# Optimization experiments

Measured on AMD Instinct MI355X. Metric: run time of the kernel, lower is better.

Reference implementation:

```python
"""Hybrid chunk-causal streaming-encoder block (Hymba-style parallel head groups).

Each layer:
  1. RMSNorm -> one combined input projection whose columns are split between
     mixer A (multi-scale causal pooling, 4 channel groups, windows 2/4/8/16)
     and mixer B (chunked spatial-gating unit, 8 head groups with 128x128
     block lower-triangular position-mixing matrices), outputs concatenated
     over head groups -> one output projection -> residual add.
  2. RMSNorm -> 4-head cross-attention into 256 memory tokens -> residual add.
  3. RMSNorm -> dense SwiGLU FFN -> residual add.
Final RMSNorm.

Inputs:  x (BATCH, SEQ, D_MODEL), mem (BATCH, 256, D_MODEL), per-layer weights
         stacked with a leading DEPTH axis.
Output:  (BATCH, SEQ, D_MODEL)
"""
import jax, jax.numpy as jnp
from jax import lax

D_MODEL = 2048
BATCH = 4
SEQ = 4096
DEPTH = 1

CHUNK = 64
N_MEM = 256
EPS = 1e-6
D_MIX = D_MODEL
D_POOL = D_MIX // 2
POOL_WINDOWS = (2, 4, 8, 16)
N_POOL_GROUPS = len(POOL_WINDOWS)
POOL_GROUP_DIM = D_POOL // N_POOL_GROUPS
D_SGU = D_MIX - D_POOL
SGU_BLOCK = 128
N_SGU_HEADS = 8
SGU_HEAD_DIM = D_SGU // N_SGU_HEADS
D_IN = D_POOL + 2 * D_SGU
N_XATTN_HEADS = 4
XATTN_HEAD_DIM = D_MODEL // N_XATTN_HEADS
D_FF = ((8 * D_MODEL // 3 + 255) // 256) * 256


def rmsnorm(x, g):
    x32 = x.astype(jnp.float32)
    y = x32 * lax.rsqrt(jnp.mean(x32 * x32, axis=-1, keepdims=True) + EPS)
    return (y * g.astype(jnp.float32)).astype(x.dtype)


def multiscale_pool(a, pool_w, pool_scale):
    """Mixer A. a: (B, S, D_POOL) -> (B, S, D_POOL).
    Group g: trailing mean over POOL_WINDOWS[g] positions (cumulative-sum form,
    divided by the number of available positions) minus the token itself,
    then a per-group linear map and a per-channel scale."""
    B, S, _ = a.shape
    a32 = a.astype(jnp.float32)
    csum = jnp.cumsum(a32, axis=1)
    pos = jnp.arange(1, S + 1, dtype=jnp.float32)[None, :, None]
    outs = []
    for g, w in enumerate(POOL_WINDOWS):
        sl = slice(g * POOL_GROUP_DIM, (g + 1) * POOL_GROUP_DIM)
        c = csum[..., sl]
        prev = jnp.pad(c, ((0, 0), (w, 0), (0, 0)))[:, :S]
        mean = (c - prev) / jnp.minimum(pos, float(w))
        outs.append(mean - a32[..., sl])
    p = jnp.stack(outs, axis=2).astype(a.dtype)
    y = jnp.einsum('bsgc,gcd->bsgd', p, pool_w)
    return y.reshape(B, S, D_POOL) * pool_scale


def spatial_gating(uv, sgu_norm_g, w_spatial, b_spatial):
    """Mixer B. uv: (B, S, 2*D_SGU) -> (B, S, D_SGU).
    u * (W_s v + b) with W_s a 128x128 position-mixing matrix per head group,
    masked block lower-triangular over CHUNK-sized blocks (chunk-causal)."""
    B, S, _ = uv.shape
    u, v = uv[..., :D_SGU], uv[..., D_SGU:]
    v = rmsnorm(v, sgu_norm_g)
    v = v.reshape(B, S // SGU_BLOCK, SGU_BLOCK, N_SGU_HEADS, SGU_HEAD_DIM)
    t = jnp.arange(SGU_BLOCK)
    mask = (t[None, :] // CHUNK) <= (t[:, None] // CHUNK)
    ws = jnp.where(mask[None], w_spatial, 0.0)
    mixed = jnp.einsum('hts,bnshc->bnthc', ws, v)
    mixed = mixed + b_spatial.T[None, None, :, :, None]
    return u * mixed.reshape(B, S, D_SGU)


def memory_cross_attention(h, m, w_q, w_k, w_v, w_o):
    """h: (B, S, D), m: (B, N_MEM, D) -> (B, S, D)."""
    B, S, _ = h.shape
    M = m.shape[1]
    q = (h @ w_q).reshape(B, S, N_XATTN_HEADS, XATTN_HEAD_DIM)
    k = (m @ w_k).reshape(B, M, N_XATTN_HEADS, XATTN_HEAD_DIM)
    v = (m @ w_v).reshape(B, M, N_XATTN_HEADS, XATTN_HEAD_DIM)
    s = jnp.einsum('bshd,bmhd->bhsm', q, k).astype(jnp.float32) * (XATTN_HEAD_DIM ** -0.5)
    p = jax.nn.softmax(s, axis=-1).astype(v.dtype)
    o = jnp.einsum('bhsm,bmhd->bshd', p, v).reshape(B, S, D_MODEL)
    return o @ w_o


def swiglu(h, w_gate, w_up, w_down):
    return (jax.nn.silu(h @ w_gate) * (h @ w_up)) @ w_down


def setup_inputs(seed: int = 0) -> dict:
    key = jax.random.key(seed)
    ks = jax.random.split(key, 24)
    L = DEPTH
    f32 = jnp.float32

    def nrm(k, shape, scale):
        return jax.random.normal(k, shape, f32) * scale

    def gain(k, shape):
        return 1.0 + 0.02 * jax.random.normal(k, shape, f32)

    return {
        "x": jax.random.normal(ks[0], (BATCH, SEQ, D_MODEL), f32),
        "mem": jax.random.normal(ks[1], (BATCH, N_MEM, D_MODEL), f32),
        "norm_mix_g": gain(ks[2], (L, D_MODEL)),
        "w_in": nrm(ks[3], (L, D_MODEL, D_IN), D_MODEL ** -0.5),
        "pool_w": nrm(ks[4], (L, N_POOL_GROUPS, POOL_GROUP_DIM, POOL_GROUP_DIM), POOL_GROUP_DIM ** -0.5),
        "pool_scale": 1.0 + 0.1 * jax.random.normal(ks[5], (L, D_POOL), f32),
        "sgu_norm_g": gain(ks[6], (L, D_SGU)),
        "w_spatial": nrm(ks[7], (L, N_SGU_HEADS, SGU_BLOCK, SGU_BLOCK), SGU_BLOCK ** -0.5),
        "b_spatial": 1.0 + 0.1 * jax.random.normal(ks[8], (L, N_SGU_HEADS, SGU_BLOCK), f32),
        "w_out": nrm(ks[9], (L, D_MIX, D_MODEL), D_MIX ** -0.5),
        "norm_xattn_g": gain(ks[10], (L, D_MODEL)),
        "norm_mem_g": gain(ks[11], (L, D_MODEL)),
        "w_q": nrm(ks[12], (L, D_MODEL, D_MODEL), D_MODEL ** -0.5),
        "w_k": nrm(ks[13], (L, D_MODEL, D_MODEL), D_MODEL ** -0.5),
        "w_v": nrm(ks[14], (L, D_MODEL, D_MODEL), D_MODEL ** -0.5),
        "w_o": nrm(ks[15], (L, D_MODEL, D_MODEL), D_MODEL ** -0.5),
        "norm_ffn_g": gain(ks[16], (L, D_MODEL)),
        "w_gate": nrm(ks[17], (L, D_MODEL, D_FF), D_MODEL ** -0.5),
        "w_up": nrm(ks[18], (L, D_MODEL, D_FF), D_MODEL ** -0.5),
        "w_down": nrm(ks[19], (L, D_FF, D_MODEL), D_FF ** -0.5),
        "final_norm_g": gain(ks[20], (D_MODEL,)),
    }


def reference(x, mem, norm_mix_g, w_in, pool_w, pool_scale, sgu_norm_g, w_spatial,
              b_spatial, w_out, norm_xattn_g, norm_mem_g, w_q, w_k, w_v, w_o,
              norm_ffn_g, w_gate, w_up, w_down, final_norm_g):
    for l in range(DEPTH):
        h = rmsnorm(x, norm_mix_g[l])
        proj = h @ w_in[l]
        y_pool = multiscale_pool(proj[..., :D_POOL], pool_w[l], pool_scale[l])
        y_sgu = spatial_gating(proj[..., D_POOL:], sgu_norm_g[l], w_spatial[l], b_spatial[l])
        x = x + jnp.concatenate([y_pool, y_sgu], axis=-1) @ w_out[l]
        h = rmsnorm(x, norm_xattn_g[l])
        m = rmsnorm(mem, norm_mem_g[l])
        x = x + memory_cross_attention(h, m, w_q[l], w_k[l], w_v[l], w_o[l])
        h = rmsnorm(x, norm_ffn_g[l])
        x = x + swiglu(h, w_gate[l], w_up[l], w_down[l])
    return rmsnorm(x, final_norm_g)
```

## Files before the change

### kernel.hip

```cpp
#include <hip/hip_runtime.h>
#include <hip/hip_cooperative_groups.h>
#include <cstdio>
#include <cstdint>
namespace cg = cooperative_groups;
namespace pg8 {
#define PG8_LAS __attribute__((address_space(3)))
typedef unsigned short bf16_t;
typedef short bf16x8 __attribute__((ext_vector_type(8)));
typedef float f32x4 __attribute__((ext_vector_type(4)));
typedef unsigned u32x4 __attribute__((ext_vector_type(4)));
constexpr int BM = 256, BK = 64, HALF = 128, HTB = HALF * BK * 2  , STAGE_BYTES = 8 * HTB, NXCD = 8, WGM = 8;

__host__ __device__ __forceinline__ int lds_byte(int r, int c) { const int st = (r >> 4) * 2 + (c >> 5), rr = r & 15, cc = c & 31, ob = rr * 64 + cc * 2; return st * 1024 + (ob ^ (((ob >> 9) & 1) << 5)); }
__host__ __device__ __forceinline__ void stage_rc(int b, int& R, int& C) { const int st = b / 1024, sb = b % 1024, swz = sb ^ (((sb >> 9) & 1) << 5); R = (st >> 1) * 16 + swz / 64; C = (st & 1) * 32 + (swz % 64) / 2; }
__host__ __device__ __forceinline__ int perm32(int rho) { const int n = rho >> 4, i = rho & 15; return 8 * (i >> 2) + 4 * n + (i & 3); }

struct Unit { int pm, pn; };
struct Gemm { const bf16_t* A; const bf16_t* Bt; int M, N, K; };

struct StaticOrder {
    int nM, nN, nwg, G, c;
    __host__ __device__ void init(int M, int N, int G_, int c_) { nM = M / BM; nN = N / BM; nwg = nM * nN; G = G_; c = c_; }
    __host__ __device__ bool next(int i, Unit& u) const {
        const long L = (long)i * G + c; if (L >= nwg) return false;
        int wgid = (int)L; { const int q = nwg / NXCD, r = nwg % NXCD, xcd = wgid % NXCD, off = wgid / NXCD; wgid = (xcd < r ? xcd * (q + 1) : r * (q + 1) + (xcd - r) * q) + off; }
        const int nig = WGM * nN, gid = wgid / nig, fm = gid * WGM, gsz = (nM - fm) < WGM ? (nM - fm) : WGM;
        u.pm = fm + ((wgid % nig) % gsz); u.pn = (wgid % nig) / gsz; return true;
    }
    __device__ __forceinline__ void a_ready(const Unit&) const {}
    __device__ __forceinline__ void done(const Unit&) const {}
};

__device__ __forceinline__ unsigned cvt_pk_bf16(float lo, float hi) { unsigned r; asm volatile("v_cvt_pk_bf16_f32 %0, %1, %2" : "=v"(r) : "v"(lo), "v"(hi)); return r; }
typedef unsigned u32x2 __attribute__((ext_vector_type(2)));
constexpr float RMS_EPS = 1e-6f;

struct EpiPlain {
    static constexpr bool PERM = true, AFTER_DRAIN = false;
    bf16_t* O; int ldc;
    __device__ __forceinline__ void operator()(const f32x4 (&acc)[2][2][4][2], const Unit& u, int wr, int wc, int fr, int fq) const {
        const int row0 = u.pm * BM + wr * 64 + fr, col0 = u.pn * BM + wc * 32 + 8 * fq;
#pragma unroll
        for (int ai = 0; ai < 2; ++ai)
#pragma unroll
            for (int m = 0; m < 4; ++m) { bf16_t* rowp = O + (size_t)(row0 + ai * HALF + m * 16) * ldc + col0;
#pragma unroll
                for (int bj = 0; bj < 2; ++bj) { const f32x4 v0 = acc[ai][bj][m][0], v1 = acc[ai][bj][m][1];
                    u32x4 w; w.x = cvt_pk_bf16(v0[0], v0[1]); w.y = cvt_pk_bf16(v0[2], v0[3]); w.z = cvt_pk_bf16(v1[0], v1[1]); w.w = cvt_pk_bf16(v1[2], v1[3]);
                    *(u32x4*)(rowp + bj * HALF) = w; } }
    }
};
struct EpiRowScale {
    static constexpr bool PERM = true, AFTER_DRAIN = false;
    bf16_t* O; int ldc; const float* SS; float inv_n;
    __device__ __forceinline__ void operator()(const f32x4 (&acc)[2][2][4][2], const Unit& u, int wr, int wc, int fr, int fq) const {
        const int row0 = u.pm * BM + wr * 64 + fr, col0 = u.pn * BM + wc * 32 + 8 * fq;
#pragma unroll
        for (int ai = 0; ai < 2; ++ai)
#pragma unroll
            for (int m = 0; m < 4; ++m) { const int row = row0 + ai * HALF + m * 16; bf16_t* rowp = O + (size_t)row * ldc + col0;
                const float rs = 1.0f / sqrtf(SS[row] * inv_n + RMS_EPS);
#pragma unroll
                for (int bj = 0; bj < 2; ++bj) { const f32x4 v0 = acc[ai][bj][m][0] * rs, v1 = acc[ai][bj][m][1] * rs;
                    u32x4 w; w.x = cvt_pk_bf16(v0[0], v0[1]); w.y = cvt_pk_bf16(v0[2], v0[3]); w.z = cvt_pk_bf16(v1[0], v1[1]); w.w = cvt_pk_bf16(v1[2], v1[3]);
                    *(u32x4*)(rowp + bj * HALF) = w; } }
    }
};
__device__ __forceinline__ float silu_mul(float g, float u) { return g * u * __builtin_amdgcn_rcpf(1.0f + __expf(-g)); }
struct EpiSwiglu {
    static constexpr bool PERM = true, AFTER_DRAIN = false;
    bf16_t* O; int ldc; const float* SS; float inv_n;
    __device__ __forceinline__ void operator()(const f32x4 (&acc)[2][2][4][2], const Unit& u, int wr, int wc, int fr, int fq) const {
        const int row0 = u.pm * BM + wr * 64 + fr, col0 = u.pn * HALF + wc * 32 + 8 * fq;
#pragma unroll
        for (int ai = 0; ai < 2; ++ai)
#pragma unroll
            for (int m = 0; m < 4; ++m) { const int row = row0 + ai * HALF + m * 16;
                const float rs = 1.0f / sqrtf(SS[row] * inv_n + RMS_EPS);
                const f32x4 g0 = acc[ai][0][m][0] * rs, g1 = acc[ai][0][m][1] * rs, u0 = acc[ai][1][m][0] * rs, u1 = acc[ai][1][m][1] * rs;
                u32x4 w;
                w.x = cvt_pk_bf16(silu_mul(g0[0], u0[0]), silu_mul(g0[1], u0[1])); w.y = cvt_pk_bf16(silu_mul(g0[2], u0[2]), silu_mul(g0[3], u0[3]));
                w.z = cvt_pk_bf16(silu_mul(g1[0], u1[0]), silu_mul(g1[1], u1[1])); w.w = cvt_pk_bf16(silu_mul(g1[2], u1[2]), silu_mul(g1[3], u1[3]));
                *(u32x4*)(O + (size_t)row * ldc + col0) = w; }
    }
};
template <bool RES_F32> struct EpiResid {
    static constexpr bool PERM = true, AFTER_DRAIN = false;
    const float* res32; const bf16_t* res16; bf16_t* xb; float* SS; int ldc;
    __device__ __forceinline__ void operator()(const f32x4 (&acc)[2][2][4][2], const Unit& u, int wr, int wc, int fr, int fq) const {
        const int col0 = u.pn * BM + wc * 32 + 8 * fq;
#pragma unroll
        for (int ai = 0; ai < 2; ++ai)
#pragma unroll
            for (int m = 0; m < 4; ++m) { const int row = u.pm * BM + ai * HALF + wr * 64 + m * 16 + fr; const size_t off = (size_t)row * ldc + col0; float s = 0.f;
#pragma unroll
                for (int bj = 0; bj < 2; ++bj) { f32x4 r0, r1;
                    if (RES_F32) { r0 = *(const f32x4*)(res32 + off + bj * HALF); r1 = *(const f32x4*)(res32 + off + bj * HALF + 4); }
                    else { const u32x4 rb = *(const u32x4*)(res16 + off + bj * HALF);
                        r0 = (f32x4){__uint_as_float(rb.x << 16), __uint_as_float(rb.x & 0xffff0000u), __uint_as_float(rb.y << 16), __uint_as_float(rb.y & 0xffff0000u)};
                        r1 = (f32x4){__uint_as_float(rb.z << 16), __uint_as_float(rb.z & 0xffff0000u), __uint_as_float(rb.w << 16), __uint_as_float(rb.w & 0xffff0000u)}; }
                    const f32x4 v0 = r0 + acc[ai][bj][m][0], v1 = r1 + acc[ai][bj][m][1];
                    u32x4 w; w.x = cvt_pk_bf16(v0[0], v0[1]); w.y = cvt_pk_bf16(v0[2], v0[3]); w.z = cvt_pk_bf16(v1[0], v1[1]); w.w = cvt_pk_bf16(v1[2], v1[3]);
                    *(u32x4*)(xb + off + bj * HALF) = w;
                    s += ((v0[0] * v0[0] + v0[1] * v0[1]) + (v0[2] * v0[2] + v0[3] * v0[3])) + ((v1[0] * v1[0] + v1[1] * v1[1]) + (v1[2] * v1[2] + v1[3] * v1[3])); }
                s += __shfl_xor(s, 16); s += __shfl_xor(s, 32); if (fq == 0) unsafeAtomicAdd(SS + row, s);
                asm volatile("" ::: "memory"); }
    }
};
template <class Epi, class Sched, bool ALIGN_EPI = false, bool SP2 = false>
__device__ __forceinline__ void gemm_phase(PG8_LAS unsigned char* lds, const Gemm g, const Sched& S, const Epi& E) {
    int tid_ = threadIdx.x; asm volatile("" : "+v"(tid_));
    const int tid = tid_, wid = __builtin_amdgcn_readfirstlane(tid >> 6), lane = tid & 63, wr = wid >> 2, wc = wid & 3, fr = lane & 15, fq = lane >> 4;
    const int K = g.K, nt = K / BK;
    unsigned voffA[2], voffB[2];
#pragma unroll
    for (int i = 0; i < 2; ++i) { int R, C; stage_rc(tid * 16 + i * 8192, R, C); const int Rb = Epi::PERM ? ((R & ~31) + perm32(R & 31)) : R;
        voffA[i] = (unsigned)(R * K + C) * 2u; voffB[i] = (unsigned)(Rb * K + C) * 2u; }
    const size_t kstep = (size_t)(BK * 2);
    const size_t hstep = (size_t)HALF * K * 2;
    const size_t tstep = 2 * hstep;
    const unsigned ldsw = (unsigned)wid * 1024u;
    const int aoff = lds_byte(wr * 64 + fr, fq * 8), boff = lds_byte(wc * 32 + fr, fq * 8);
#define PG8_SA(b, h) (((b) * 2 + (h)) * HTB)
#define PG8_SB(b, h) ((4 + (b) * 2 + (h)) * HTB)
#define PG8_STAGE(bufoff, gbase, voff) do { _Pragma("unroll") for (int _i = 0; _i < 2; ++_i) \
        __builtin_amdgcn_global_load_lds((const unsigned*)((const char*)(gbase) + (voff)[_i]), (PG8_LAS unsigned*)(lds + (bufoff) + ldsw + _i * 8192), 16, 0, 0); } while (0)
#define PG8_LDA(dst, b, h) do { _Pragma("unroll") for (int m = 0; m < 4; ++m) _Pragma("unroll") for (int k = 0; k < 2; ++k) dst[m][k] = *(const PG8_LAS bf16x8*)(lds + PG8_SA(b, h) + aoff + m * 2048 + k * 1024); } while (0)
#define PG8_LDB(dst, b, h) do { _Pragma("unroll") for (int n = 0; n < 2; ++n) _Pragma("unroll") for (int k = 0; k < 2; ++k) dst[n][k] = *(const PG8_LAS bf16x8*)(lds + PG8_SB(b, h) + boff + n * 2048 + k * 1024); } while (0)
#define PG8_MMA(ai, bj, At, Bt) do { __builtin_amdgcn_s_setprio(1); _Pragma("unroll") for (int m = 0; m < 4; ++m) _Pragma("unroll") for (int n = 0; n < 2; ++n) _Pragma("unroll") for (int k = 0; k < 2; ++k) \
        acc[ai][bj][m][n] = __builtin_amdgcn_mfma_f32_16x16x32_bf16(Bt[n][k], At[m][k], acc[ai][bj][m][n], 0, 0, 0); __builtin_amdgcn_s_setprio(0); } while (0)
#define PG8_WAIT_V(n) asm volatile("s_waitcnt vmcnt(" #n ")" ::: "memory")
#define PG8_WAIT_L(n) asm volatile("s_waitcnt lgkmcnt(" #n ")" ::: "memory")
#define PG8_BAR __builtin_amdgcn_s_barrier()
#define PG8_SCHED __builtin_amdgcn_sched_barrier(0)
    Unit cur, nxt; int ui = 0;
    if (!S.next(0, cur)) return;
    f32x4 acc[2][2][4][2];
#pragma unroll
    for (int a = 0; a < 2; ++a)
#pragma unroll
        for (int b = 0; b < 2; ++b)
#pragma unroll
            for (int m = 0; m < 4; ++m)
#pragma unroll
                for (int n = 0; n < 2; ++n) acc[a][b][m][n] = (f32x4){0.f, 0.f, 0.f, 0.f};
    bf16x8 At[4][2], B0[2][2], B1[2][2];
    const char* cA = (const char*)g.A + (size_t)cur.pm * tstep; const char* cB = (const char*)g.Bt + (size_t)cur.pn * tstep;
    S.a_ready(cur);
    if constexpr (SP2) {
        PG8_STAGE(PG8_SB(0, 0), cB, voffB); PG8_STAGE(PG8_SB(0, 1), cB + hstep, voffB); PG8_STAGE(PG8_SA(0, 0), cA, voffA); PG8_STAGE(PG8_SA(0, 1), cA + hstep, voffA);
        if (wr == 1) PG8_BAR;
        PG8_WAIT_V(2); PG8_BAR;
        PG8_STAGE(PG8_SB(1, 0), cB + kstep, voffB); PG8_STAGE(PG8_SA(1, 0), cA + kstep, voffA); PG8_STAGE(PG8_SB(1, 1), cB + hstep + kstep, voffB);
        PG8_WAIT_V(6); PG8_BAR;
    } else {
        PG8_STAGE(PG8_SB(0, 0), cB, voffB); PG8_STAGE(PG8_SA(0, 0), cA, voffA); PG8_STAGE(PG8_SB(0, 1), cB + hstep, voffB); PG8_STAGE(PG8_SA(0, 1), cA + hstep, voffA);
        if (wr == 1) PG8_BAR;
        PG8_WAIT_V(4); PG8_BAR;
        PG8_STAGE(PG8_SB(1, 0), cB + kstep, voffB); PG8_STAGE(PG8_SA(1, 0), cA + kstep, voffA); PG8_STAGE(PG8_SB(1, 1), cB + hstep + kstep, voffB);
        PG8_WAIT_V(6); PG8_BAR;
    }
    for (;;) {
        const bool has_next = S.next(ui + 1, nxt);
        const char* nA = has_next ? (const char*)g.A + (size_t)nxt.pm * tstep : cA; const char* nB = has_next ? (const char*)g.Bt + (size_t)nxt.pn * tstep : cB;
        for (int t = 0; t < nt; t += 2) {
            const bool last = (t == nt - 2);
            const char* a1 = cA + (size_t)(t + 1) * kstep;
            const char* a2 = last ? nA : cA + (size_t)(t + 2) * kstep; const char* b2 = last ? nB : cB + (size_t)(t + 2) * kstep;
            const char* a3 = a2 + kstep; const char* b3 = b2 + kstep;
            if (last && has_next) S.a_ready(nxt);
            if constexpr (SP2) {
            PG8_LDB(B0, 0, 0); PG8_LDB(B1, 0, 1); PG8_SCHED; PG8_LDA(At, 0, 0); PG8_STAGE(PG8_SA(1, 1), a1 + hstep, voffA);
            PG8_WAIT_V(8); PG8_WAIT_L(0); PG8_BAR; PG8_MMA(0, 0, At, B0); PG8_MMA(0, 1, At, B1); PG8_BAR; PG8_SCHED;
            PG8_LDA(At, 0, 1); PG8_STAGE(PG8_SB(0, 0), b2, voffB); PG8_STAGE(PG8_SB(0, 1), b2 + hstep, voffB); PG8_STAGE(PG8_SA(0, 0), a2, voffA);
            PG8_WAIT_V(8); PG8_WAIT_L(0); PG8_BAR; PG8_MMA(1, 0, At, B0); PG8_MMA(1, 1, At, B1); PG8_BAR; PG8_SCHED;
            PG8_LDB(B0, 1, 0); PG8_LDB(B1, 1, 1); PG8_SCHED; PG8_LDA(At, 1, 0); PG8_STAGE(PG8_SA(0, 1), a2 + hstep, voffA);
            PG8_WAIT_V(8); PG8_WAIT_L(0); PG8_BAR; PG8_MMA(0, 0, At, B0); PG8_MMA(0, 1, At, B1); PG8_BAR; PG8_SCHED;
            PG8_LDA(At, 1, 1); PG8_STAGE(PG8_SB(1, 0), b3, voffB); PG8_STAGE(PG8_SB(1, 1), b3 + hstep, voffB); PG8_STAGE(PG8_SA(1, 0), a3, voffA);
            PG8_WAIT_V(8); PG8_WAIT_L(0); PG8_BAR; PG8_MMA(1, 0, At, B0); PG8_MMA(1, 1, At, B1); PG8_BAR; PG8_SCHED;
            } else {
            PG8_LDB(B0, 0, 0); PG8_SCHED; PG8_LDA(At, 0, 0); PG8_STAGE(PG8_SA(1, 1), a1 + hstep, voffA);
            PG8_WAIT_L(8); PG8_BAR; PG8_WAIT_L(0); PG8_MMA(0, 0, At, B0); PG8_BAR; PG8_SCHED;
            PG8_LDB(B1, 0, 1); PG8_STAGE(PG8_SB(0, 0), b2, voffB);
            PG8_BAR; PG8_WAIT_L(0); PG8_MMA(0, 1, At, B1); PG8_BAR;
            PG8_LDA(At, 0, 1); PG8_STAGE(PG8_SA(0, 0), a2, voffA);
            PG8_BAR; PG8_WAIT_L(0); PG8_MMA(1, 0, At, B0); PG8_BAR; PG8_SCHED;
            PG8_STAGE(PG8_SB(0, 1), b2 + hstep, voffB);
            PG8_WAIT_V(6); PG8_BAR; PG8_MMA(1, 1, At, B1); PG8_BAR;
            PG8_LDB(B0, 1, 0); PG8_SCHED; PG8_LDA(At, 1, 0); PG8_STAGE(PG8_SA(0, 1), a2 + hstep, voffA);
            PG8_WAIT_L(8); PG8_BAR; PG8_WAIT_L(0); PG8_MMA(0, 0, At, B0); PG8_BAR; PG8_SCHED;
            PG8_LDB(B1, 1, 1); PG8_STAGE(PG8_SB(1, 0), b3, voffB);
            PG8_BAR; PG8_WAIT_L(0); PG8_MMA(0, 1, At, B1); PG8_BAR;
            PG8_LDA(At, 1, 1); PG8_STAGE(PG8_SA(1, 0), a3, voffA);
            PG8_BAR; PG8_WAIT_L(0); PG8_MMA(1, 0, At, B0); PG8_BAR; PG8_SCHED;
            PG8_STAGE(PG8_SB(1, 1), b3 + hstep, voffB);
            PG8_WAIT_V(6); PG8_BAR; PG8_MMA(1, 1, At, B1); PG8_BAR;
            }
        }
        if constexpr (ALIGN_EPI) { if (wr == 0) PG8_BAR; }
        if constexpr (!Epi::AFTER_DRAIN) { E(acc, cur, wr, wc, fr, fq); S.done(cur); }
        if (!has_next) break;
#pragma unroll
        for (int a = 0; a < 2; ++a)
#pragma unroll
            for (int b = 0; b < 2; ++b)
#pragma unroll
                for (int m = 0; m < 4; ++m)
#pragma unroll
                    for (int n = 0; n < 2; ++n) acc[a][b][m][n] = (f32x4){0.f, 0.f, 0.f, 0.f};
        cur = nxt; cA = nA; cB = nB; ++ui;
        if constexpr (ALIGN_EPI) { if (wr == 1) PG8_BAR; }
    }
    PG8_WAIT_V(0);
    if constexpr (!ALIGN_EPI) { if (wr == 0) PG8_BAR; }
    PG8_BAR;
    if constexpr (Epi::AFTER_DRAIN) { E.fused(acc, cur, wr, wc, fr, fq, lds, wid, lane); S.done(cur); }
#undef PG8_SA
#undef PG8_SB
#undef PG8_STAGE
#undef PG8_LDA
#undef PG8_LDB
#undef PG8_MMA
#undef PG8_WAIT_V
#undef PG8_WAIT_L
#undef PG8_BAR
#undef PG8_SCHED
}
}
#define LAS __attribute__((address_space(3)))
using pg8::bf16_t; using pg8::bf16x8; using pg8::f32x4; using pg8::u32x4; using pg8::u32x2; using pg8::cvt_pk_bf16; using pg8::RMS_EPS;
constexpr int BATCH = 4, SEQ = 4096, D = 2048, M = BATCH * SEQ, NMEM = 256, MM = BATCH * NMEM, DFF = 5632, DPOOL = 1024, DSGU = 1024;
constexpr int NWAVES = 8, NTHR = NWAVES * 64;
constexpr int LDS_BYTES = 147456;
constexpr size_t MiB = 1u << 20;
constexpr size_t WS_SS1 = 0, WS_SS2 = 65536, WS_SS3 = 131072, WS_BAR = 196608, WS_ZERO_BYTES = 262144;
constexpr size_t WS_WIN = 1 * MiB, WS_WOUT = 13 * MiB, WS_WQ = 21 * MiB, WS_WK = 29 * MiB, WS_WV = 37 * MiB, WS_WO = 45 * MiB, WS_WGU = 53 * MiB, WS_WD = 97 * MiB;
constexpr size_t WS_PW = 119 * MiB, WS_WSP = 119 * MiB + 512 * 1024;
constexpr size_t WS_MN = 120 * MiB, WS_KB = 124 * MiB, WS_VTM = 128 * MiB;
constexpr size_t WS_XB = 132 * MiB;
constexpr size_t WS_HG = 196 * MiB;
constexpr size_t WS_PAU = 196 * MiB, WS_Q = 196 * MiB, WS_VT = 260 * MiB, WS_Y = 292 * MiB, WS_O = 292 * MiB;
constexpr size_t WS_END = 372 * MiB;

__device__ __forceinline__ float bf_lo(unsigned w) { return __uint_as_float(w << 16); }
__device__ __forceinline__ float bf_hi(unsigned w) { return __uint_as_float(w & 0xffff0000u); }
__device__ __forceinline__ float wave_sum(float v) {
#pragma unroll
    for (int o = 1; o < 64; o <<= 1) v += __shfl_xor(v, o);
    return v;
}
#define LDS_WAIT() asm volatile("s_waitcnt lgkmcnt(0)" ::: "memory")
#define MFMA16(a, b, c) __builtin_amdgcn_mfma_f32_16x16x32_bf16((a), (b), (c), 0, 0, 0)

#define XB_TMO      128
#define XB_XCNT(j)  (256  + 64 * (j))
#define XB_XSUB(j)  (1280 + 64 * (j))
#define XB_XGEN(j)  (2304 + 64 * (j))
#define XB_TOP      3328
#define XB_TOPGEN   3392
#define XCD_BAR_WORDS 3456
#define XB_SPIN_CAP (1u << 18)

__device__ __forceinline__ unsigned xb_ld(unsigned* p)              { return __hip_atomic_load(p, __ATOMIC_RELAXED, __HIP_MEMORY_SCOPE_AGENT); }
__device__ __forceinline__ unsigned xb_add(unsigned* p, unsigned v) { return __hip_atomic_fetch_add(p, v, __ATOMIC_RELAXED, __HIP_MEMORY_SCOPE_AGENT); }
__device__ __forceinline__ unsigned xb_xcc_id() { return (unsigned)__builtin_amdgcn_s_getreg((3 << 11) | 20) & 0xFu; }
#define XB_SPIN(cond, bar) do { unsigned _sp = 0; while (cond) { __builtin_amdgcn_s_sleep(1); \
    if ((++_sp & 255u) == 0u) { if (xb_ld(&(bar)[XB_TMO])) break; if (_sp > XB_SPIN_CAP) { atomicAdd(&(bar)[XB_TMO], 1u); break; } } } } while (0)

struct XcdBarrier {
    unsigned* bar; unsigned x;
    volatile LAS unsigned* st;
};

__device__ __forceinline__ XcdBarrier xcd_barrier_post(unsigned* bar, volatile LAS unsigned* st) {
    XcdBarrier b; b.bar = bar; b.x = xb_xcc_id(); b.st = st;
    if (threadIdx.x == 0) (void)xb_add(&bar[XB_XCNT(b.x)], 1u);
    return b;
}
__device__ __forceinline__ void xcd_barrier_complete(unsigned* bar, unsigned x, unsigned& nloc, unsigned& nx) {
    const unsigned G = gridDim.x * gridDim.y * gridDim.z;
    unsigned sum, cnt, mine, sp = 0u;
    for (;;) {
        sum = 0u; cnt = 0u; mine = 0u;
#pragma unroll
        for (unsigned j = 0; j < 16; ++j) { const unsigned c = xb_ld(&bar[XB_XCNT(j)]); sum += c; cnt += (c > 0u) ? 1u : 0u; mine = (j == x) ? c : mine; }
        if (sum == G) break;
        __builtin_amdgcn_s_sleep(1);
        if ((++sp & 255u) == 0u) { if (xb_ld(&bar[XB_TMO])) break; if (sp > XB_SPIN_CAP) { atomicAdd(&bar[XB_TMO], 1u); break; } }
    }
    nloc = mine > 0u ? mine : 1u; nx = cnt > 0u ? cnt : 1u;
}

__device__ __forceinline__ void xcd_barrier(const XcdBarrier& b) {
    asm volatile("s_waitcnt vmcnt(0)" ::: "memory");
    __syncthreads();
    if (threadIdx.x == 0) {
        unsigned* bar = b.bar;
        __builtin_amdgcn_s_waitcnt(0);
        unsigned nloc = b.st[0], nx = b.st[1];
        if (nloc == 0u) { xcd_barrier_complete(bar, b.x, nloc, nx); b.st[0] = nloc; b.st[1] = nx; }
        const unsigned old = xb_add(&bar[XB_XSUB(b.x)], 1u);
        const unsigned gen = old / nloc;
        if (old + 1u == (gen + 1u) * nloc) {
            __builtin_amdgcn_fence(__ATOMIC_RELEASE, "agent");
            asm volatile("s_waitcnt vmcnt(0)" ::: "memory");
            const unsigned og = xb_add(&bar[XB_TOP], 1u);
            const unsigned tg = og / nx;
            if (og + 1u == (tg + 1u) * nx) xb_add(&bar[XB_TOPGEN], 1u);
            else XB_SPIN(xb_ld(&bar[XB_TOPGEN]) == tg, bar);
            __builtin_amdgcn_fence(__ATOMIC_ACQUIRE, "agent");
            xb_add(&bar[XB_XGEN(b.x)], 1u);
            asm volatile("s_waitcnt vmcnt(0)" ::: "memory");
        } else {
            XB_SPIN(xb_ld(&bar[XB_XGEN(b.x)]) == gen, bar);
            __builtin_amdgcn_fence(__ATOMIC_ACQUIRE, "agent");
            asm volatile("s_waitcnt vmcnt(0)" ::: "memory");
        }
    }
    __syncthreads();
}

__device__ __forceinline__ void tr_item(const float* W, int ldw, int k0, int n0, bf16_t* WT, int ldt, int orow0, const float* kgain, const float* nscale, LAS float* scr, int lane) {
#pragma unroll 4
    for (int i = 0; i < 16; ++i) { const int kk = 4 * i + (lane >> 4), nn = (lane & 15) * 4;
// ... 142 lines not shown
        __syncthreads();
    }
}
__device__ __forceinline__ void attn_unit(LAS unsigned char* lds, int unit, const bf16_t* Q, const bf16_t* KB, const bf16_t* VTM, bf16_t* O, int tid) {
    asm volatile("" : "+v"(tid));
    const int lane = tid & 63, wave = tid >> 6, fr = lane & 15, fq = lane >> 4, wr = wave >> 1, wc = wave & 1;
    const int qt = unit & 31, h = (unit >> 5) & 3, b = unit >> 7;
    const int R0 = b * SEQ + qt * 128;
    LAS unsigned char* P = lds;
    LAS float* xm = (LAS float*)(lds + 67584);
    LAS float* xs = xm + 256;
    f32x4 acc[2][8];
#pragma unroll
    for (int m = 0; m < 2; ++m)
#pragma unroll
        for (int n = 0; n < 8; ++n) acc[m][n] = (f32x4){0.f, 0.f, 0.f, 0.f};
    const bf16_t* qp = Q + (size_t)(R0 + wr * 32 + fr) * D + h * 512 + fq * 8;
    const bf16_t* kp = KB + (size_t)(b * NMEM + wc * 128 + fr) * D + h * 512 + fq * 8;
#pragma unroll 2
    for (int ks = 0; ks < 16; ++ks) { bf16x8 a[2], bb[8];
#pragma unroll
        for (int m = 0; m < 2; ++m) a[m] = *(const bf16x8*)(qp + (size_t)m * 16 * D + ks * 32);
#pragma unroll
        for (int n = 0; n < 8; ++n) bb[n] = *(const bf16x8*)(kp + (size_t)n * 16 * D + ks * 32);
#pragma unroll
        for (int m = 0; m < 2; ++m)
#pragma unroll
            for (int n = 0; n < 8; ++n) acc[m][n] = MFMA16(bb[n], a[m], acc[m][n]); }
    const float sc = 0.044194173824159216f;
#pragma unroll
    for (int m = 0; m < 2; ++m) { float v = -3.0e38f;
#pragma unroll
        for (int n = 0; n < 8; ++n) { acc[m][n] = acc[m][n] * sc; v = fmaxf(v, fmaxf(fmaxf(acc[m][n][0], acc[m][n][1]), fmaxf(acc[m][n][2], acc[m][n][3]))); }
        v = fmaxf(v, __shfl_xor(v, 16)); v = fmaxf(v, __shfl_xor(v, 32));
        if (fq == 0) xm[wc * 128 + wr * 32 + m * 16 + fr] = v; }
    __syncthreads();
#pragma unroll
    for (int m = 0; m < 2; ++m) { const int row = wr * 32 + m * 16 + fr; const float mx = fmaxf(xm[row], xm[128 + row]); float s = 0.f;
#pragma unroll
        for (int n = 0; n < 8; ++n) { const float p0 = __expf(acc[m][n][0] - mx), p1 = __expf(acc[m][n][1] - mx), p2 = __expf(acc[m][n][2] - mx), p3 = __expf(acc[m][n][3] - mx);
            s += (p0 + p1) + (p2 + p3);
            u32x2 o; o.x = cvt_pk_bf16(p0, p1); o.y = cvt_pk_bf16(p2, p3);
            *(LAS u32x2*)(P + row * 528 + (wc * 128 + n * 16 + fq * 4) * 2) = o; }
        s += __shfl_xor(s, 16); s += __shfl_xor(s, 32);
        if (fq == 0) xs[wc * 128 + row] = s; }
    __syncthreads();
    float inv[2];
#pragma unroll
    for (int m = 0; m < 2; ++m) { const int row = wr * 32 + m * 16 + fr; inv[m] = 1.0f / (xs[row] + xs[128 + row]); }
    f32x4 o[2][16];
#pragma unroll
    for (int m = 0; m < 2; ++m)
#pragma unroll
        for (int n = 0; n < 16; ++n) o[m][n] = (f32x4){0.f, 0.f, 0.f, 0.f};
    const bf16_t* vp = VTM + (size_t)(h * 512 + wc * 256 + fr) * MM + b * NMEM + fq * 8;
    for (int ks = 0; ks < 8; ++ks) { bf16x8 a[2];
#pragma unroll
        for (int m = 0; m < 2; ++m) a[m] = *(const LAS bf16x8*)(P + (wr * 32 + m * 16 + fr) * 528 + (ks * 32 + fq * 8) * 2);
#pragma unroll
        for (int n = 0; n < 16; ++n) { const bf16x8 bv = *(const bf16x8*)(vp + (size_t)n * 16 * MM + ks * 32);
#pragma unroll
            for (int m = 0; m < 2; ++m) o[m][n] = MFMA16(bv, a[m], o[m][n]); } }
#pragma unroll
    for (int m = 0; m < 2; ++m) { const size_t rowoff = (size_t)(R0 + wr * 32 + m * 16 + fr) * D + h * 512 + wc * 256 + fq * 4;
#pragma unroll
        for (int n = 0; n < 16; ++n) { const f32x4 v = o[m][n] * inv[m]; u32x2 w; w.x = cvt_pk_bf16(v[0], v[1]); w.y = cvt_pk_bf16(v[2], v[3]); *(u32x2*)(O + rowoff + n * 16) = w; } }
    __syncthreads();
}

#ifndef REP_P0
#define REP_P0 1
#endif
#ifndef REP_P0N
#define REP_P0N 1
#endif
#ifndef REP_P1
#define REP_P1 1
#endif
#ifndef REP_P3
#define REP_P3 1
#endif
#ifndef REP_P7
#define REP_P7 1
#endif
#ifndef REP_P2
#define REP_P2 1
#endif
#ifndef REP_P5
#define REP_P5 1
#endif
#ifndef REP_SYNC
#define REP_SYNC 1
#endif
#ifndef REP_P4
#define REP_P4 1
#endif
struct Args { const float* in[21]; float* out; unsigned char* ws; };
#define GEMM_PHASE(EPI, g, S, E) pg8::gemm_phase<EPI, pg8::StaticOrder, true, true>(lds, g, S, E)
__global__ void __launch_bounds__(NTHR, 2) mk_fwd(Args a) {
    extern __shared__ __attribute__((aligned(16))) unsigned char lds_raw[];
    LAS unsigned char* lds = (LAS unsigned char*)lds_raw;
    cg::grid_group grid = cg::this_grid();
    const int G = gridDim.x, bx = blockIdx.x;
    volatile LAS unsigned* bar_st = (volatile LAS unsigned*)(lds + LDS_BYTES - 64);
    if (threadIdx.x < 2) bar_st[threadIdx.x] = 0u;
    __syncthreads();
    const XcdBarrier xbar = xcd_barrier_post((unsigned*)(a.ws + WS_BAR), bar_st);
#define TID_FRESH() ({ int t_ = threadIdx.x; asm volatile("" : "+v"(t_)); t_; })
    const float *x = a.in[0], *mem = a.in[1], *norm_mix_g = a.in[2], *w_in = a.in[3], *pool_w = a.in[4], *pool_scale = a.in[5], *sgu_norm_g = a.in[6], *w_spatial = a.in[7], *b_spatial = a.in[8],
                *w_out = a.in[9], *norm_xattn_g = a.in[10], *norm_mem_g = a.in[11], *w_q = a.in[12], *w_k = a.in[13], *w_v = a.in[14], *w_o = a.in[15], *norm_ffn_g = a.in[16],
                *w_gate = a.in[17], *w_up = a.in[18], *w_down = a.in[19], *final_norm_g = a.in[20];
    float* out = a.out; unsigned char* ws = a.ws;
    float *SS1 = (float*)(ws + WS_SS1), *SS2 = (float*)(ws + WS_SS2), *SS3 = (float*)(ws + WS_SS3);
    bf16_t *Win_t = (bf16_t*)(ws + WS_WIN), *Wout_t = (bf16_t*)(ws + WS_WOUT), *Wq_t = (bf16_t*)(ws + WS_WQ), *Wk_t = (bf16_t*)(ws + WS_WK), *Wv_t = (bf16_t*)(ws + WS_WV), *Wo_t = (bf16_t*)(ws + WS_WO),
           *Wgu_t = (bf16_t*)(ws + WS_WGU), *Wd_t = (bf16_t*)(ws + WS_WD), *PWt = (bf16_t*)(ws + WS_PW), *WSb = (bf16_t*)(ws + WS_WSP), *MN = (bf16_t*)(ws + WS_MN), *KB = (bf16_t*)(ws + WS_KB),
           *VTM = (bf16_t*)(ws + WS_VTM), *XB = (bf16_t*)(ws + WS_XB), *HG = (bf16_t*)(ws + WS_HG), *PAU = (bf16_t*)(ws + WS_PAU), *Qb = (bf16_t*)(ws + WS_Q), *VT = (bf16_t*)(ws + WS_VT),
           *Yb = (bf16_t*)(ws + WS_Y), *Ob = (bf16_t*)(ws + WS_O);

    {
        const int tid = TID_FRESH(), lane = tid & 63, wave = __builtin_amdgcn_readfirstlane(tid >> 6);
        LAS float* scr = (LAS float*)(lds + wave * 16640);
        const int gw = bx * NWAVES + wave, NGW = G * NWAVES;
        constexpr int I_IN = 32 * 48, I_SQ = 32 * 32, I_GU = 32 * 88, I_DN = 88 * 32, I_PW = 4 * 16;
        constexpr int NITEMS = I_IN + 5 * I_SQ + 2 * I_GU + I_DN + I_PW;
        for (int it = gw; it < NITEMS * REP_P0; it += NGW) {
            int r = it % NITEMS;
            if (r < I_IN) { tr_item(w_in, 3072, (r / 48) * 64, (r % 48) * 64, Win_t, D, (r % 48) * 64, nullptr, nullptr, scr, lane); continue; } r -= I_IN;
            if (r < I_SQ) { tr_item(w_out, D, (r / 32) * 64, (r % 32) * 64, Wout_t, D, (r % 32) * 64, nullptr, nullptr, scr, lane); continue; } r -= I_SQ;
            if (r < I_SQ) { tr_item(w_q, D, (r / 32) * 64, (r % 32) * 64, Wq_t, D, (r % 32) * 64, norm_xattn_g, nullptr, scr, lane); continue; } r -= I_SQ;
            if (r < I_SQ) { tr_item(w_k, D, (r / 32) * 64, (r % 32) * 64, Wk_t, D, (r % 32) * 64, nullptr, nullptr, scr, lane); continue; } r -= I_SQ;
            if (r < I_SQ) { tr_item(w_v, D, (r / 32) * 64, (r % 32) * 64, Wv_t, D, (r % 32) * 64, nullptr, nullptr, scr, lane); continue; } r -= I_SQ;
            if (r < I_SQ) { tr_item(w_o, D, (r / 32) * 64, (r % 32) * 64, Wo_t, D, (r % 32) * 64, nullptr, nullptr, scr, lane); continue; } r -= I_SQ;
            if (r < 2 * I_GU) { const int up = r >= I_GU; if (up) r -= I_GU; const int n0 = (r % 88) * 64;
                tr_item(up ? w_up : w_gate, DFF, (r / 88) * 64, n0, Wgu_t, D, (n0 >> 7) * 256 + (n0 & 127) + up * 128, norm_ffn_g, nullptr, scr, lane); continue; } r -= 2 * I_GU;
            if (r < I_DN) { tr_item(w_down, D, (r / 32) * 64, (r % 32) * 64, Wd_t, DFF, (r % 32) * 64, nullptr, nullptr, scr, lane); continue; } r -= I_DN;
            { const int g = r >> 4, q = r & 15; tr_item(pool_w + (size_t)g * 65536, 256, (q >> 2) * 64, (q & 3) * 64, PWt + (size_t)g * 65536, 256, (q & 3) * 64, nullptr, pool_scale + g * 256 + (q & 3) * 64, scr, lane); }
        }
        for (int i = bx * NTHR + tid; i < 8 * 128 * 128 / 4; i += G * NTHR) { const f32x4 v = *((const f32x4*)w_spatial + i); const int s = (i * 4) & 127, t = ((i * 4) >> 7) & 127;
            const bool keep = (s >> 6) <= (t >> 6); u32x2 o; o.x = keep ? cvt_pk_bf16(v[0], v[1]) : 0u; o.y = keep ? cvt_pk_bf16(v[2], v[3]) : 0u; *((u32x2*)WSb + i) = o; }
        for (int mm = gw; mm < M * REP_P0N; mm += NGW) { const int m = mm & (M - 1); norm_row_bf16(x + (size_t)m * D, norm_mix_g, XB + (size_t)m * D, lane); }
        for (int m = gw; m < MM; m += NGW) norm_row_bf16(mem + (size_t)m * D, norm_mem_g, MN + (size_t)m * D, lane);
    }
    for (int rep = 0; rep < REP_SYNC; ++rep) grid.sync();
    for (int rep = 0; rep < REP_P1; ++rep) {
        { pg8::Gemm g{XB, Win_t, M, 2048, D}; pg8::StaticOrder S; S.init(M, 2048, G, bx); pg8::EpiPlain E{PAU, D}; GEMM_PHASE(pg8::EpiPlain, g, S, E); }
        { pg8::Gemm g{Win_t + (size_t)2048 * D, XB, 1024, M, D}; pg8::StaticOrder S; S.init(1024, M, G, bx); pg8::EpiPlain E{VT, M}; GEMM_PHASE(pg8::EpiPlain, g, S, E); }
        { pg8::Gemm g{MN, Wk_t, MM, D, D}; pg8::StaticOrder S; S.init(MM, D, G, bx); pg8::EpiPlain E{KB, D}; GEMM_PHASE(pg8::EpiPlain, g, S, E); }
        { pg8::Gemm g{Wv_t, MN, D, MM, D}; pg8::StaticOrder S; S.init(D, MM, G, (bx + G - 32) % G); pg8::EpiPlain E{VTM, MM}; GEMM_PHASE(pg8::EpiPlain, g, S, E); }
    }
    xcd_barrier(xbar);
    for (int uu = bx; uu < 256 * REP_P2; uu += G) { const int u = uu & 255; if (u & 1) pool_unit(lds, u >> 1, PAU, Yb, PWt, (int)threadIdx.x); else sgu_unit(lds, u >> 1, VT, PAU, Yb, WSb, sgu_norm_g, b_spatial, (int)threadIdx.x); }
    xcd_barrier(xbar);
    for (int rep = 0; rep < REP_P3; ++rep) { pg8::Gemm g{Yb, Wout_t, M, D, D}; pg8::StaticOrder S; S.init(M, D, G, bx); pg8::EpiResid<true> E{x, nullptr, XB, rep ? (float*)(ws + WS_VT) : SS1, D}; GEMM_PHASE(pg8::EpiResid<true>, g, S, E); }
    xcd_barrier(xbar);
    for (int rep = 0; rep < REP_P4; ++rep) { pg8::Gemm g{XB, Wq_t, M, D, D}; pg8::StaticOrder S; S.init(M, D, G, bx); pg8::EpiRowScale E{Qb, D, SS1, 1.0f / D}; GEMM_PHASE(pg8::EpiRowScale, g, S, E); }
    xcd_barrier(xbar);
    for (int u = bx; u < 512 * REP_P5; u += G) attn_unit(lds, u & 511, Qb, KB, VTM, Ob, (int)threadIdx.x);
    xcd_barrier(xbar);
    { pg8::Gemm g{Ob, Wo_t, M, D, D}; pg8::StaticOrder S; S.init(M, D, G, bx); pg8::EpiResid<false> E{nullptr, XB, XB, SS2, D}; GEMM_PHASE(pg8::EpiResid<false>, g, S, E); }
    xcd_barrier(xbar);
    for (int rep = 0; rep < REP_P7; ++rep) { pg8::Gemm g{XB, Wgu_t, M, 2 * DFF, D}; pg8::StaticOrder S; S.init(M, 2 * DFF, G, bx); pg8::EpiSwiglu E{HG, DFF, SS2, 1.0f / D}; GEMM_PHASE(pg8::EpiSwiglu, g, S, E); }
    xcd_barrier(xbar);
    { pg8::Gemm g{HG, Wd_t, M, D, DFF}; pg8::StaticOrder S; S.init(M, D, G, bx); pg8::EpiResid<false> E{nullptr, XB, XB, SS3, D}; GEMM_PHASE(pg8::EpiResid<false>, g, S, E); }
    xcd_barrier(xbar);
    { const int tid = TID_FRESH(), lane = tid & 63, wave = __builtin_amdgcn_readfirstlane(tid >> 6); const int gw = bx * NWAVES + wave, NGW = G * NWAVES; for (int m = gw; m < M; m += NGW) norm_row_out(XB + (size_t)m * D, SS3[m], final_norm_g, out + (size_t)m * D, lane); }
}

extern "C" void kernel_launch(void* const* d_in, const int* in_sizes, int n_in, void* d_out, int out_size, void* d_ws, size_t ws_size, hipStream_t stream) {
    static int grid = 0;
    if (grid == 0) {
        if (n_in != 21 || in_sizes[0] != M * D || out_size != M * D || ws_size < WS_END) { fprintf(stderr, "kernel_launch: unexpected shapes (n_in %d, in0 %d, out %d, ws %zu); nothing launched\n", n_in, n_in > 0 ? in_sizes[0] : -1, out_size, ws_size); grid = -1; return; }
        int dev = 0, cus = 0, per_cu = 0;
        if (hipGetDevice(&dev) != hipSuccess || hipDeviceGetAttribute(&cus, hipDeviceAttributeMultiprocessorCount, dev) != hipSuccess) { grid = -1; return; }
        if (hipFuncSetAttribute((const void*)mk_fwd, hipFuncAttributeMaxDynamicSharedMemorySize, LDS_BYTES) != hipSuccess) { fprintf(stderr, "kernel_launch: hipFuncSetAttribute failed\n"); grid = -1; return; }
        if (hipOccupancyMaxActiveBlocksPerMultiprocessor(&per_cu, (const void*)mk_fwd, NTHR, LDS_BYTES) != hipSuccess || per_cu < 1) { fprintf(stderr, "kernel_launch: occupancy query says %d blocks per CU\n", per_cu); (void)hipGetLastError(); grid = -1; return; }
        grid = cus * per_cu;
    }
    if (grid < 0) return;
    if (hipMemsetAsync(d_ws, 0, WS_ZERO_BYTES, stream) != hipSuccess) { fprintf(stderr, "kernel_launch: hipMemsetAsync failed\n"); return; }
    Args a{};
    for (int i = 0; i < 21; ++i) a.in[i] = (const float*)d_in[i];
    a.out = (float*)d_out; a.ws = (unsigned char*)d_ws;
    void* args[] = {&a};
    const hipError_t e = hipLaunchCooperativeKernel((const void*)mk_fwd, dim3(grid), dim3(NTHR), args, LDS_BYTES, stream);
    if (e != hipSuccess) fprintf(stderr, "kernel_launch: cooperative launch failed: %s (grid %d)\n", hipGetErrorString(e), grid);
}
```

Baseline: 1.885 ms.

## Replace custom attention units with two tiled GEMM phases and softmax epilogues

Cross-attention into the 256 memory tokens now runs as two passes through the shared pipelined GEMM engine instead of the hand-written attn_unit. The first pass computes QK^T per head and writes unnormalized exp probabilities to workspace in an epilogue that finds the row max through LDS, along with partial row sums. The second pass multiplies P by V^T and normalizes by the summed partials. The gemm_phase gains a leading-dimension field and per-scheduler pointer functions to support strided head slices. The cost is an extra grid barrier and a round trip of the probability matrix through global memory.

```diff
diff --git a/kernel.hip b/kernel.hip
--- a/kernel.hip
+++ b/kernel.hip
@@ -16,7 +16,7 @@
 __host__ __device__ __forceinline__ int perm32(int rho) { const int n = rho >> 4, i = rho & 15; return 8 * (i >> 2) + 4 * n + (i & 3); }
 
 struct Unit { int pm, pn; };
-struct Gemm { const bf16_t* A; const bf16_t* Bt; int M, N, K; };
+struct Gemm { const bf16_t* A; const bf16_t* Bt; int M, N, K, ld; };
 
 struct StaticOrder {
     int nM, nN, nwg, G, c;
@@ -29,6 +29,24 @@
     }
     __device__ __forceinline__ void a_ready(const Unit&) const {}
     __device__ __forceinline__ void done(const Unit&) const {}
+    __device__ __forceinline__ const char* pA(const Gemm& g, const Unit& u) const { return (const char*)g.A + (size_t)u.pm * BM * g.ld * 2; }
+    __device__ __forceinline__ const char* pB(const Gemm& g, const Unit& u) const { return (const char*)g.Bt + (size_t)u.pn * BM * g.ld * 2; }
+};
+struct AttnSOrder {
+    int G, c;
+    __device__ bool next(int i, Unit& u) const { const int L = i * G + c; if (L >= 256) return false; u.pm = L >> 2; u.pn = L & 3; return true; }
+    __device__ __forceinline__ void a_ready(const Unit&) const {}
+    __device__ __forceinline__ void done(const Unit&) const {}
+    __device__ __forceinline__ const char* pA(const Gemm& g, const Unit& u) const { return (const char*)(g.A + (size_t)u.pm * BM * 2048 + u.pn * 512); }
+    __device__ __forceinline__ const char* pB(const Gemm& g, const Unit& u) const { return (const char*)(g.Bt + (size_t)(u.pm >> 4) * 256 * 2048 + u.pn * 512); }
+};
+struct AttnPVOrder {
+    int G, c;
+    __device__ bool next(int i, Unit& u) const { const int L = i * G + c; if (L >= 512) return false; u.pm = L >> 3; u.pn = L & 7; return true; }
+    __device__ __forceinline__ void a_ready(const Unit&) const {}
+    __device__ __forceinline__ void done(const Unit&) const {}
+    __device__ __forceinline__ const char* pA(const Gemm& g, const Unit& u) const { return (const char*)(g.A + (size_t)u.pm * BM * 1024 + (u.pn >> 1) * 256); }
+    __device__ __forceinline__ const char* pB(const Gemm& g, const Unit& u) const { return (const char*)(g.Bt + (size_t)u.pn * BM * 1024 + (u.pm >> 4) * 256); }
 };
 
 __device__ __forceinline__ unsigned cvt_pk_bf16(float lo, float hi) { unsigned r; asm volatile("v_cvt_pk_bf16_f32 %0, %1, %2" : "=v"(r) : "v"(lo), "v"(hi)); return r; }
@@ -82,6 +100,54 @@
                 w.x = cvt_pk_bf16(silu_mul(g0[0], u0[0]), silu_mul(g0[1], u0[1])); w.y = cvt_pk_bf16(silu_mul(g0[2], u0[2]), silu_mul(g0[3], u0[3]));
                 w.z = cvt_pk_bf16(silu_mul(g1[0], u1[0]), silu_mul(g1[1], u1[1])); w.w = cvt_pk_bf16(silu_mul(g1[2], u1[2]), silu_mul(g1[3], u1[3]));
                 *(u32x4*)(O + (size_t)row * ldc + col0) = w; }
+    }
+};
+struct EpiSoftmax {
+    static constexpr bool PERM = true, AFTER_DRAIN = false;
+    bf16_t* P; float* RSP; __attribute__((address_space(3))) float* xm; float sl2;
+    __device__ __forceinline__ void operator()(const f32x4 (&acc)[2][2][4][2], const Unit& u, int wr, int wc, int fr, int fq) const {
+        const int h = u.pn;
+#pragma unroll
+        for (int ai = 0; ai < 2; ++ai)
+#pragma unroll
+            for (int m = 0; m < 4; ++m) { float v = -3.0e38f;
+#pragma unroll
+                for (int bj = 0; bj < 2; ++bj)
+#pragma unroll
+                    for (int n = 0; n < 2; ++n) { const f32x4 x = acc[ai][bj][m][n]; v = fmaxf(v, fmaxf(fmaxf(x[0], x[1]), fmaxf(x[2], x[3]))); }
+                v = fmaxf(v, __shfl_xor(v, 16)); v = fmaxf(v, __shfl_xor(v, 32));
+                if (fq == 0) xm[(ai * HALF + wr * 64 + m * 16 + fr) * 4 + wc] = v; }
+        asm volatile("s_waitcnt lgkmcnt(0)" ::: "memory"); __builtin_amdgcn_s_barrier(); asm volatile("" ::: "memory");
+#pragma unroll
+        for (int ai = 0; ai < 2; ++ai)
+#pragma unroll
+            for (int m = 0; m < 4; ++m) { const int r = ai * HALF + wr * 64 + m * 16 + fr; const int row = u.pm * BM + r;
+                const f32x4 mm = *(const __attribute__((address_space(3))) f32x4*)(xm + r * 4); const float mx = fmaxf(fmaxf(mm[0], mm[1]), fmaxf(mm[2], mm[3])) * sl2; float s = 0.f;
+#pragma unroll
+                for (int bj = 0; bj < 2; ++bj) { f32x4 p0, p1;
+#pragma unroll
+                    for (int j = 0; j < 4; ++j) { p0[j] = __builtin_amdgcn_exp2f(acc[ai][bj][m][0][j] * sl2 - mx); p1[j] = __builtin_amdgcn_exp2f(acc[ai][bj][m][1][j] * sl2 - mx); }
+                    s += ((p0[0] + p0[1]) + (p0[2] + p0[3])) + ((p1[0] + p1[1]) + (p1[2] + p1[3]));
+                    u32x4 w; w.x = cvt_pk_bf16(p0[0], p0[1]); w.y = cvt_pk_bf16(p0[2], p0[3]); w.z = cvt_pk_bf16(p1[0], p1[1]); w.w = cvt_pk_bf16(p1[2], p1[3]);
+                    *(u32x4*)(P + (size_t)row * 1024 + h * 256 + bj * HALF + wc * 32 + 8 * fq) = w; }
+                s += __shfl_xor(s, 16); s += __shfl_xor(s, 32);
+                if (fq == 0) RSP[(size_t)row * 16 + h * 4 + wc] = s; }
+    }
+};
+struct EpiAttnOut {
+    static constexpr bool PERM = true, AFTER_DRAIN = false;
+    bf16_t* O; const float* RSP;
+    __device__ __forceinline__ void operator()(const f32x4 (&acc)[2][2][4][2], const Unit& u, int wr, int wc, int fr, int fq) const {
+        const int row0 = u.pm * BM + wr * 64 + fr, col0 = u.pn * BM + wc * 32 + 8 * fq, h = u.pn >> 1;
+#pragma unroll
+        for (int ai = 0; ai < 2; ++ai)
+#pragma unroll
+            for (int m = 0; m < 4; ++m) { const int row = row0 + ai * HALF + m * 16; bf16_t* rowp = O + (size_t)row * 2048 + col0;
+                const f32x4 ps = *(const f32x4*)(RSP + (size_t)row * 16 + h * 4); const float rs = 1.0f / ((ps[0] + ps[1]) + (ps[2] + ps[3]));
+#pragma unroll
+                for (int bj = 0; bj < 2; ++bj) { const f32x4 v0 = acc[ai][bj][m][0] * rs, v1 = acc[ai][bj][m][1] * rs;
+                    u32x4 w; w.x = cvt_pk_bf16(v0[0], v0[1]); w.y = cvt_pk_bf16(v0[2], v0[3]); w.z = cvt_pk_bf16(v1[0], v1[1]); w.w = cvt_pk_bf16(v1[2], v1[3]);
+                    *(u32x4*)(rowp + bj * HALF) = w; } }
     }
 };
 template <bool RES_F32> struct EpiResid {
@@ -111,14 +177,13 @@
 __device__ __forceinline__ void gemm_phase(PG8_LAS unsigned char* lds, const Gemm g, const Sched& S, const Epi& E) {
     int tid_ = threadIdx.x; asm volatile("" : "+v"(tid_));
     const int tid = tid_, wid = __builtin_amdgcn_readfirstlane(tid >> 6), lane = tid & 63, wr = wid >> 2, wc = wid & 3, fr = lane & 15, fq = lane >> 4;
-    const int K = g.K, nt = K / BK;
+    const int K = g.ld, nt = g.K / BK;
     unsigned voffA[2], voffB[2];
 #pragma unroll
     for (int i = 0; i < 2; ++i) { int R, C; stage_rc(tid * 16 + i * 8192, R, C); const int Rb = Epi::PERM ? ((R & ~31) + perm32(R & 31)) : R;
         voffA[i] = (unsigned)(R * K + C) * 2u; voffB[i] = (unsigned)(Rb * K + C) * 2u; }
     const size_t kstep = (size_t)(BK * 2);
     const size_t hstep = (size_t)HALF * K * 2;
-    const size_t tstep = 2 * hstep;
     const unsigned ldsw = (unsigned)wid * 1024u;
     const int aoff = lds_byte(wr * 64 + fr, fq * 8), boff = lds_byte(wc * 32 + fr, fq * 8);
 #define PG8_SA(b, h) (((b) * 2 + (h)) * HTB)
@@ -145,7 +210,7 @@
 #pragma unroll
                 for (int n = 0; n < 2; ++n) acc[a][b][m][n] = (f32x4){0.f, 0.f, 0.f, 0.f};
     bf16x8 At[4][2], B0[2][2], B1[2][2];
-    const char* cA = (const char*)g.A + (size_t)cur.pm * tstep; const char* cB = (const char*)g.Bt + (size_t)cur.pn * tstep;
+    const char* cA = S.pA(g, cur); const char* cB = S.pB(g, cur);
     S.a_ready(cur);
     if constexpr (SP2) {
         PG8_STAGE(PG8_SB(0, 0), cB, voffB); PG8_STAGE(PG8_SB(0, 1), cB + hstep, voffB); PG8_STAGE(PG8_SA(0, 0), cA, voffA); PG8_STAGE(PG8_SA(0, 1), cA + hstep, voffA);
@@ -162,7 +227,7 @@
     }
     for (;;) {
         const bool has_next = S.next(ui + 1, nxt);
-        const char* nA = has_next ? (const char*)g.A + (size_t)nxt.pm * tstep : cA; const char* nB = has_next ? (const char*)g.Bt + (size_t)nxt.pn * tstep : cB;
+        const char* nA = has_next ? S.pA(g, nxt) : cA; const char* nB = has_next ? S.pB(g, nxt) : cB;
         for (int t = 0; t < nt; t += 2) {
             const bool last = (t == nt - 2);
             const char* a1 = cA + (size_t)(t + 1) * kstep;
@@ -240,6 +305,8 @@
 constexpr size_t WS_XB = 132 * MiB;
 constexpr size_t WS_HG = 196 * MiB;
 constexpr size_t WS_PAU = 196 * MiB, WS_Q = 196 * MiB, WS_VT = 260 * MiB, WS_Y = 292 * MiB, WS_O = 292 * MiB;
+constexpr size_t WS_PM = 260 * MiB;
+constexpr size_t WS_RSP = 356 * MiB;
 constexpr size_t WS_END = 372 * MiB;
 
 __device__ __forceinline__ float bf_lo(unsigned w) { return __uint_as_float(w << 16); }
@@ -548,6 +615,9 @@
 #endif
 #ifndef REP_P7
 #define REP_P7 1
+#endif
+#ifndef OLD_ATTN
+#define OLD_ATTN 0
 #endif
 #ifndef REP_P2
 #define REP_P2 1
@@ -609,25 +679,36 @@
     }
     for (int rep = 0; rep < REP_SYNC; ++rep) grid.sync();
     for (int rep = 0; rep < REP_P1; ++rep) {
-        { pg8::Gemm g{XB, Win_t, M, 2048, D}; pg8::StaticOrder S; S.init(M, 2048, G, bx); pg8::EpiPlain E{PAU, D}; GEMM_PHASE(pg8::EpiPlain, g, S, E); }
-        { pg8::Gemm g{Win_t + (size_t)2048 * D, XB, 1024, M, D}; pg8::StaticOrder S; S.init(1024, M, G, bx); pg8::EpiPlain E{VT, M}; GEMM_PHASE(pg8::EpiPlain, g, S, E); }
-        { pg8::Gemm g{MN, Wk_t, MM, D, D}; pg8::StaticOrder S; S.init(MM, D, G, bx); pg8::EpiPlain E{KB, D}; GEMM_PHASE(pg8::EpiPlain, g, S, E); }
-        { pg8::Gemm g{Wv_t, MN, D, MM, D}; pg8::StaticOrder S; S.init(D, MM, G, (bx + G - 32) % G); pg8::EpiPlain E{VTM, MM}; GEMM_PHASE(pg8::EpiPlain, g, S, E); }
+        { pg8::Gemm g{XB, Win_t, M, 2048, D, D}; pg8::StaticOrder S; S.init(M, 2048, G, bx); pg8::EpiPlain E{PAU, D}; GEMM_PHASE(pg8::EpiPlain, g, S, E); }
+        { pg8::Gemm g{Win_t + (size_t)2048 * D, XB, 1024, M, D, D}; pg8::StaticOrder S; S.init(1024, M, G, bx); pg8::EpiPlain E{VT, M}; GEMM_PHASE(pg8::EpiPlain, g, S, E); }
+        { pg8::Gemm g{MN, Wk_t, MM, D, D, D}; pg8::StaticOrder S; S.init(MM, D, G, bx); pg8::EpiPlain E{KB, D}; GEMM_PHASE(pg8::EpiPlain, g, S, E); }
+        { pg8::Gemm g{Wv_t, MN, D, MM, D, D}; pg8::StaticOrder S; S.init(D, MM, G, (bx + G - 32) % G); pg8::EpiPlain E{VTM, MM}; GEMM_PHASE(pg8::EpiPlain, g, S, E); }
     }
     xcd_barrier(xbar);
     for (int uu = bx; uu < 256 * REP_P2; uu += G) { const int u = uu & 255; if (u & 1) pool_unit(lds, u >> 1, PAU, Yb, PWt, (int)threadIdx.x); else sgu_unit(lds, u >> 1, VT, PAU, Yb, WSb, sgu_norm_g, b_spatial, (int)threadIdx.x); }
     xcd_barrier(xbar);
-    for (int rep = 0; rep < REP_P3; ++rep) { pg8::Gemm g{Yb, Wout_t, M, D, D}; pg8::StaticOrder S; S.init(M, D, G, bx); pg8::EpiResid<true> E{x, nullptr, XB, rep ? (float*)(ws + WS_VT) : SS1, D}; GEMM_PHASE(pg8::EpiResid<true>, g, S, E); }
-    xcd_barrier(xbar);
-    for (int rep = 0; rep < REP_P4; ++rep) { pg8::Gemm g{XB, Wq_t, M, D, D}; pg8::StaticOrder S; S.init(M, D, G, bx); pg8::EpiRowScale E{Qb, D, SS1, 1.0f / D}; GEMM_PHASE(pg8::EpiRowScale, g, S, E); }
-    xcd_barrier(xbar);
+    for (int rep = 0; rep < REP_P3; ++rep) { pg8::Gemm g{Yb, Wout_t, M, D, D, D}; pg8::StaticOrder S; S.init(M, D, G, bx); pg8::EpiResid<true> E{x, nullptr, XB, rep ? (float*)(ws + WS_VT) : SS1, D}; GEMM_PHASE(pg8::EpiResid<true>, g, S, E); }
+    xcd_barrier(xbar);
+    for (int rep = 0; rep < REP_P4; ++rep) { pg8::Gemm g{XB, Wq_t, M, D, D, D}; pg8::StaticOrder S; S.init(M, D, G, bx); pg8::EpiRowScale E{Qb, D, SS1, 1.0f / D}; GEMM_PHASE(pg8::EpiRowScale, g, S, E); }
+    xcd_barrier(xbar);
+#if OLD_ATTN
     for (int u = bx; u < 512 * REP_P5; u += G) attn_unit(lds, u & 511, Qb, KB, VTM, Ob, (int)threadIdx.x);
     xcd_barrier(xbar);
-    { pg8::Gemm g{Ob, Wo_t, M, D, D}; pg8::StaticOrder S; S.init(M, D, G, bx); pg8::EpiResid<false> E{nullptr, XB, XB, SS2, D}; GEMM_PHASE(pg8::EpiResid<false>, g, S, E); }
-    xcd_barrier(xbar);
-    for (int rep = 0; rep < REP_P7; ++rep) { pg8::Gemm g{XB, Wgu_t, M, 2 * DFF, D}; pg8::StaticOrder S; S.init(M, 2 * DFF, G, bx); pg8::EpiSwiglu E{HG, DFF, SS2, 1.0f / D}; GEMM_PHASE(pg8::EpiSwiglu, g, S, E); }
-    xcd_barrier(xbar);
-    { pg8::Gemm g{HG, Wd_t, M, D, DFF}; pg8::StaticOrder S; S.init(M, D, G, bx); pg8::EpiResid<false> E{nullptr, XB, XB, SS3, D}; GEMM_PHASE(pg8::EpiResid<false>, g, S, E); }
+#else
+    for (int rep = 0; rep < REP_P5; ++rep) {
+    { pg8::Gemm g{Qb, KB, M, 1024, 512, D}; pg8::AttnSOrder S{G, bx}; pg8::EpiSoftmax E{(bf16_t*)(ws + WS_PM), (float*)(ws + WS_RSP), (LAS float*)(lds + 131072), 0.044194173824159216f * 1.4426950408889634f};
+      pg8::gemm_phase<pg8::EpiSoftmax, pg8::AttnSOrder, true, true>(lds, g, S, E); }
+    xcd_barrier(xbar);
+    { pg8::Gemm g{(const bf16_t*)(ws + WS_PM), VTM, M, 2048, 256, 1024}; pg8::AttnPVOrder S{G, bx}; pg8::EpiAttnOut E{Ob, (const float*)(ws + WS_RSP)};
+      pg8::gemm_phase<pg8::EpiAttnOut, pg8::AttnPVOrder, true, true>(lds, g, S, E); }
+    xcd_barrier(xbar);
+    }
+#endif
+    { pg8::Gemm g{Ob, Wo_t, M, D, D, D}; pg8::StaticOrder S; S.init(M, D, G, bx); pg8::EpiResid<false> E{nullptr, XB, XB, SS2, D}; GEMM_PHASE(pg8::EpiResid<false>, g, S, E); }
+    xcd_barrier(xbar);
+    for (int rep = 0; rep < REP_P7; ++rep) { pg8::Gemm g{XB, Wgu_t, M, 2 * DFF, D, D}; pg8::StaticOrder S; S.init(M, 2 * DFF, G, bx); pg8::EpiSwiglu E{HG, DFF, SS2, 1.0f / D}; GEMM_PHASE(pg8::EpiSwiglu, g, S, E); }
+    xcd_barrier(xbar);
+    { pg8::Gemm g{HG, Wd_t, M, D, DFF, DFF}; pg8::StaticOrder S; S.init(M, D, G, bx); pg8::EpiResid<false> E{nullptr, XB, XB, SS3, D}; GEMM_PHASE(pg8::EpiResid<false>, g, S, E); }
     xcd_barrier(xbar);
     { const int tid = TID_FRESH(), lane = tid & 63, wave = __builtin_amdgcn_readfirstlane(tid >> 6); const int gw = bx * NWAVES + wave, NGW = G * NWAVES; for (int m = gw; m < M; m += NGW) norm_row_out(XB + (size_t)m * D, SS3[m], final_norm_g, out + (size_t)m * D, lane); }
 }
```

Result: faster. 1.770 ms (-6.1%).
